# Kernel tuning notes

Hardware: AMD Instinct MI355X
Metric: run time of the kernel (lower is better)

## Reference

```python
import math
import jax, jax.numpy as jnp
from jax import lax
import numpy as np

D_MODEL = 1024
BATCH = 8
SEQ = 4096
DEPTH = 4

CTX_LEN = 256
GRID_W = 64
HEAD_DIM = 64
A_HEADS = 8
A_KV_HEADS = 2
A_GROUP = A_HEADS // A_KV_HEADS
A_WINDOW = 128
A_BLOCK = 128
B_HEADS = 4
NA_ROWS = 8
NA_COLS = 16
NA_QCOLS = 16
C_HEADS = 4
C_Q_RANK = 256
C_KV_RANK = 128
C_NOPE = 64
C_ROPE = 32
C_V = 64
C_BLOCK = 128
MIX_WIDTH = A_HEADS * HEAD_DIM + B_HEADS * HEAD_DIM + C_HEADS * C_V
IN_WIDTHS = (A_HEADS * HEAD_DIM, A_KV_HEADS * HEAD_DIM, A_KV_HEADS * HEAD_DIM,
             B_HEADS * HEAD_DIM, B_HEADS * HEAD_DIM, B_HEADS * HEAD_DIM,
             C_Q_RANK, C_KV_RANK, C_ROPE)
IN_WIDTH = (A_HEADS + 2 * A_KV_HEADS + 3 * B_HEADS) * HEAD_DIM + C_Q_RANK + C_KV_RANK + C_ROPE
D_FF = 4 * D_MODEL
N_MOD = 6
ROPE_BASE = 10000.0
EPS = 1e-6
NEG_INF = -1e30


def rmsnorm(x, g):
    xf = x.astype(jnp.float32)
    y = xf * lax.rsqrt(jnp.mean(jnp.square(xf), axis=-1, keepdims=True) + EPS)
    return (y * g.astype(jnp.float32)).astype(x.dtype)


def modulate(h, shift, scale):
    return h * (1 + scale) + shift


def split_cols(p):
    outs, off = [], 0
    for w in IN_WIDTHS:
        outs.append(p[..., off:off + w])
        off += w
    return outs


def split_heads(t, h):
    return t.reshape(*t.shape[:-1], h, t.shape[-1] // h)


def rope_1d(x, pos):
    half = x.shape[-1] // 2
    freqs = ROPE_BASE ** (-jnp.arange(half, dtype=jnp.float32) / half)
    ang = pos.astype(jnp.float32)[:, None] * freqs
    cos = jnp.cos(ang)[:, None, :].astype(x.dtype)
    sin = jnp.sin(ang)[:, None, :].astype(x.dtype)
    x1, x2 = x[..., :half], x[..., half:]
    return jnp.concatenate([x1 * cos - x2 * sin, x1 * sin + x2 * cos], axis=-1)


def axial_rope(x, row, col):
    n = x.shape[-1] // 2
    return jnp.concatenate([rope_1d(x[..., :n], row), rope_1d(x[..., n:], col)], axis=-1)


def joint_softmax(parts, sink=None):
    parts = [p.astype(jnp.float32) for p in parts]
    m = parts[0].max(axis=-1, keepdims=True)
    for p in parts[1:]:
        m = jnp.maximum(m, p.max(axis=-1, keepdims=True))
    if sink is not None:
        sink = sink.astype(jnp.float32)
        m = jnp.maximum(m, sink)
    exps = [jnp.exp(p - m) for p in parts]
    denom = exps[0].sum(axis=-1, keepdims=True)
    for e in exps[1:]:
        denom = denom + e.sum(axis=-1, keepdims=True)
    if sink is not None:
        denom = denom + jnp.exp(sink - m)
    return [e / denom for e in exps]


def dense_attention(q, k, v, sink=None):
    scale = q.shape[-1] ** -0.5
    s = jnp.einsum('bqhd,bkhd->bhqk', q, k) * scale
    (p,) = joint_softmax([s], None if sink is None else sink[:, None, None])
    return jnp.einsum('bhqk,bkhd->bqhd', p.astype(v.dtype), v)


def windowed_gqa(q, k, v, k_ctx, v_ctx, sink):
    B, S, _, d = q.shape
    nb = S // A_BLOCK
    qb = q.reshape(B, nb, A_BLOCK, A_KV_HEADS, A_GROUP, d)
    pad = ((0, 0), (A_BLOCK, A_BLOCK), (0, 0), (0, 0))

    def band(t):
        tb = jnp.pad(t, pad).reshape(B, nb + 2, A_BLOCK, A_KV_HEADS, d)
        return jnp.concatenate([tb[:, :-2], tb[:, 1:-1], tb[:, 2:]], axis=2)

    kb, vb = band(k), band(v)
    qi = np.arange(A_BLOCK)[:, None]
    ks = np.arange(3 * A_BLOCK)[None, :]
    rel = ks - A_BLOCK - qi
    kpos = (np.arange(nb)[:, None, None] - 1) * A_BLOCK + ks[None]
    mask = (np.abs(rel)[None] <= A_WINDOW) & (kpos >= 0) & (kpos < S)
    scale = d ** -0.5
    s_loc = jnp.einsum('bnqkgd,bnskd->bnkgqs', qb, kb) * scale
    s_loc = jnp.where(mask[None, :, None, None], s_loc.astype(jnp.float32), NEG_INF)
    s_ctx = jnp.einsum('bnqkgd,bckd->bnkgqc', qb, k_ctx) * scale
    p_loc, p_ctx = joint_softmax([s_loc, s_ctx], sink.reshape(A_KV_HEADS, A_GROUP)[:, :, None, None])
    o = (jnp.einsum('bnkgqs,bnskd->bnqkgd', p_loc.astype(v.dtype), vb)
         + jnp.einsum('bnkgqc,bckd->bnqkgd', p_ctx.astype(v.dtype), v_ctx))
    return o.reshape(B, S, A_HEADS * d)


def na_layout(rows):
    kr, kc = min(NA_ROWS, rows), NA_COLS
    qr, qc = math.gcd(rows, NA_ROWS), NA_QCOLS
    krb, kcb = min(qr - 1 + kr, rows), min(qc - 1 + kc, GRID_W)
    nrb, ncb = rows // qr, GRID_W // qc
    q_r = np.arange(nrb)[:, None] * qr + np.arange(qr)[None, :]
    q_c = np.arange(ncb)[:, None] * qc + np.arange(qc)[None, :]
    w_r = np.clip(q_r - kr // 2, 0, rows - kr)
    w_c = np.clip(q_c - kc // 2, 0, GRID_W - kc)
    k_r = np.minimum(w_r[:, 0], rows - krb)[:, None] + np.arange(krb)[None, :]
    k_c = np.minimum(w_c[:, 0], GRID_W - kcb)[:, None] + np.arange(kcb)[None, :]
    qr6 = q_r[:, None, :, None, None, None]
    qc6 = q_c[None, :, None, :, None, None]
    wr6 = w_r[:, None, :, None, None, None]
    wc6 = w_c[None, :, None, :, None, None]
    kr6 = k_r[:, None, None, None, :, None]
    kc6 = k_c[None, :, None, None, None, :]
    shape6 = (nrb, ncb, qr, qc, krb, kcb)

    def flat(a):
        return np.broadcast_to(a, shape6).reshape(nrb, ncb, qr * qc, krb * kcb)

    mask = flat((kr6 >= wr6) & (kr6 < wr6 + kr) & (kc6 >= wc6) & (kc6 < wc6 + kc))
    d_r = flat(np.clip(kr6 - qr6, 1 - NA_ROWS, NA_ROWS - 1) + NA_ROWS - 1)
    d_c = flat(np.clip(kc6 - qc6, 1 - NA_COLS, NA_COLS - 1) + NA_COLS - 1)
    key_tok = (k_r[:, None, :, None] * GRID_W + k_c[None, :, None, :]).reshape(nrb, ncb, krb * kcb)
    return qr, qc, nrb, ncb, mask, d_r, d_c, key_tok


def neighbourhood_attention(q, k, v, k_ctx, v_ctx, rpb):
    B, S, H, d = q.shape
    rows = S // GRID_W
    qr, qc, nrb, ncb, mask, d_r, d_c, key_tok = na_layout(rows)
    qb = q.reshape(B, nrb, qr, ncb, qc, H, d).transpose(0, 1, 3, 2, 4, 5, 6).reshape(B, nrb, ncb, qr * qc, H, d)
    kg = k[:, key_tok]
    vg = v[:, key_tok]
    scale = d ** -0.5
    bias = rpb[:, d_r, d_c].transpose(1, 2, 0, 3, 4)
    s_loc = jnp.einsum('bijqhd,bijkhd->bijhqk', qb, kg) * scale
    s_loc = jnp.where(mask[:, :, None], s_loc.astype(jnp.float32) + bias.astype(jnp.float32), NEG_INF)
    s_ctx = jnp.einsum('bijqhd,bchd->bijhqc', qb, k_ctx) * scale
    p_loc, p_ctx = joint_softmax([s_loc, s_ctx])
    o = (jnp.einsum('bijhqk,bijkhd->bijqhd', p_loc.astype(v.dtype), vg)
         + jnp.einsum('bijhqc,bchd->bijqhd', p_ctx.astype(v.dtype), v_ctx))
    o = o.reshape(B, nrb, ncb, qr, qc, H, d).transpose(0, 1, 3, 2, 4, 5, 6)
    return o.reshape(B, S, H * d)


def mla_q(cq, g, w_uq):
    q = split_heads(rmsnorm(cq, g) @ w_uq, C_HEADS)
    return q[..., :C_NOPE], q[..., C_NOPE:]


def mla_kv(ckv, g, w_ukv):
    kv = split_heads(rmsnorm(ckv, g) @ w_ukv, C_HEADS)
    return kv[..., :C_NOPE], kv[..., C_NOPE:]


def mla_latent(q_nope, q_rope, k_nope, k_rope, v, kn_ctx, kr_ctx, v_ctx):
    B, S, H, _ = q_nope.shape
    kn_all = jnp.concatenate([k_nope, kn_ctx], axis=1)
    kr_all = jnp.concatenate([k_rope, kr_ctx], axis=1)
    v_all = jnp.concatenate([v, v_ctx], axis=1)
    scale = (C_NOPE + C_ROPE) ** -0.5
    nb = S // C_BLOCK

    def block(args):
        qn, qp = args
        s = jnp.einsum('bqhd,bkhd->bhqk', qn, kn_all) + jnp.einsum('bqhr,bkr->bhqk', qp, kr_all)
        (p,) = joint_softmax([s * scale])
        return jnp.einsum('bhqk,bkhd->bqhd', p.astype(v_all.dtype), v_all)

    def to_blocks(t):
        return jnp.moveaxis(t.reshape(B, nb, C_BLOCK, *t.shape[2:]), 1, 0)

    o = lax.map(block, (to_blocks(q_nope), to_blocks(q_rope)))
    return jnp.moveaxis(o, 0, 1).reshape(B, S, H * C_V)


def sq_relu_mlp(h, w1, w2):
    return jnp.square(jax.nn.relu(h @ w1)) @ w2


def setup_inputs(seed: int = 0) -> dict:
    key = jax.random.key(seed)
    ks = jax.random.split(key, 19)

    def nrm(k, shape, s):
        return jax.random.normal(k, shape, jnp.float32) * s

    def gain(k, shape):
        return 1.0 + 0.1 * jax.random.normal(k, shape, jnp.float32)

    return {
        'x': nrm(ks[0], (BATCH, SEQ, D_MODEL), 1.0),
        'c': nrm(ks[1], (BATCH, D_MODEL), 1.0),
        'ctx': nrm(ks[2], (BATCH, CTX_LEN, D_MODEL), 1.0),
        'c_ctx': nrm(ks[3], (D_MODEL,), 1.0),
        'w_ada': nrm(ks[4], (DEPTH, D_MODEL, N_MOD * D_MODEL), 0.5 * D_MODEL ** -0.5),
        'b_ada': nrm(ks[5], (DEPTH, N_MOD * D_MODEL), 0.02),
        'norm1_g': gain(ks[6], (DEPTH, D_MODEL)),
        'norm2_g': gain(ks[7], (DEPTH, D_MODEL)),
        'w_in': nrm(ks[8], (DEPTH, D_MODEL, IN_WIDTH), D_MODEL ** -0.5),
        'attn_sink': nrm(ks[9], (DEPTH, A_HEADS), 0.5),
        'na_rpb': nrm(ks[10], (DEPTH, B_HEADS, 2 * NA_ROWS - 1, 2 * NA_COLS - 1), 0.2),
        'mla_q_norm_g': gain(ks[11], (DEPTH, C_Q_RANK)),
        'mla_w_uq': nrm(ks[12], (DEPTH, C_Q_RANK, C_HEADS * (C_NOPE + C_ROPE)), C_Q_RANK ** -0.5),
        'mla_kv_norm_g': gain(ks[13], (DEPTH, C_KV_RANK)),
        'mla_w_ukv': nrm(ks[14], (DEPTH, C_KV_RANK, C_HEADS * (C_NOPE + C_V)), C_KV_RANK ** -0.5),
        'w_out': nrm(ks[15], (DEPTH, MIX_WIDTH, D_MODEL), MIX_WIDTH ** -0.5),
        'w_mlp_in': nrm(ks[16], (DEPTH, D_MODEL, D_FF), D_MODEL ** -0.5),
        'w_mlp_out': nrm(ks[17], (DEPTH, D_FF, D_MODEL), D_FF ** -0.5),
        'final_norm_g': gain(ks[18], (D_MODEL,)),
    }


def reference(x, c, ctx, c_ctx, w_ada, b_ada, norm1_g, norm2_g, w_in, attn_sink, na_rpb,
              mla_q_norm_g, mla_w_uq, mla_kv_norm_g, mla_w_ukv, w_out, w_mlp_in, w_mlp_out,
              final_norm_g):
    B, S, _ = x.shape
    C = ctx.shape[1]
    tok = jnp.arange(S)
    row, col = tok // GRID_W, tok % GRID_W
    silu_c = jax.nn.silu(c)
    silu_cc = jax.nn.silu(c_ctx)
    for l in range(DEPTH):
        last = l == DEPTH - 1
        mod_x = jnp.split((silu_c @ w_ada[l] + b_ada[l])[:, None, :], N_MOD, axis=-1)
        mod_c = jnp.split(silu_cc @ w_ada[l] + b_ada[l], N_MOD, axis=-1)

        hx = modulate(rmsnorm(x, norm1_g[l]), mod_x[0], mod_x[1])
        hc = modulate(rmsnorm(ctx, norm1_g[l]), mod_c[0], mod_c[1])
        xa_q, xa_k, xa_v, xb_q, xb_k, xb_v, xc_q, xc_kv, xc_kr = split_cols(hx @ w_in[l])
        ca_q, ca_k, ca_v, cb_q, cb_k, cb_v, cc_q, cc_kv, cc_kr = split_cols(hc @ w_in[l])

# ... rest of the reference not shown
```

## Files before the change

### kernel.hip

```cpp
#include <hip/hip_runtime.h>
#include <hip/hip_cooperative_groups.h>
#include <cstdio>
#include <cstdint>
namespace cg = cooperative_groups;
namespace pg8 {
#define PG8_LAS __attribute__((address_space(3)))
typedef unsigned short bf16_t;
typedef short bf16x8 __attribute__((ext_vector_type(8)));
typedef float f32x4 __attribute__((ext_vector_type(4)));
typedef unsigned u32x4 __attribute__((ext_vector_type(4)));
constexpr int BM = 256, BK = 64, HALF = 128, HTB = HALF * BK * 2  , STAGE_BYTES = 8 * HTB, NXCD = 8, WGM = 8;

__host__ __device__ __forceinline__ int lds_byte(int r, int c) { const int st = (r >> 4) * 2 + (c >> 5), rr = r & 15, cc = c & 31, ob = rr * 64 + cc * 2; return st * 1024 + (ob ^ (((ob >> 9) & 1) << 5)); }
__host__ __device__ __forceinline__ void stage_rc(int b, int& R, int& C) { const int st = b / 1024, sb = b % 1024, swz = sb ^ (((sb >> 9) & 1) << 5); R = (st >> 1) * 16 + swz / 64; C = (st & 1) * 32 + (swz % 64) / 2; }
__host__ __device__ __forceinline__ int perm32(int rho) { const int n = rho >> 4, i = rho & 15; return 8 * (i >> 2) + 4 * n + (i & 3); }

struct Unit { int pm, pn, kb; };
struct Gemm { const bf16_t* A; const bf16_t* Bt; int M, N, K, ld; };

struct StaticOrder {
    int nM, nN, nwg, G, c;
    __host__ __device__ void init(int M, int N, int G_, int c_) { nM = M / BM; nN = N / BM; nwg = nM * nN; G = G_; c = c_; }
    __host__ __device__ bool next(int i, Unit& u) const {
        const long L = (long)i * G + c; if (L >= nwg) return false;
// ... 478 lines not shown
    LDS_WAIT();
}

DI void gemv9_item(const float* W, int ldw, int nvalid, int n0, const LAS float* sl, LAS float* red, const float* addb, float* out, int ldo, const int tid) {
    const int col = tid & 31, kg = tid >> 5, n = n0 + col;
    float acc[9];
#pragma unroll
    for (int mi = 0; mi < 9; ++mi) acc[mi] = 0.f;
    if (n < nvalid) {
        const float* w = W + (size_t)(kg * 64) * ldw + n;
#pragma unroll 16
        for (int k = 0; k < 64; ++k) { const float wv = w[(size_t)k * ldw];
#pragma unroll
            for (int mi = 0; mi < 9; ++mi) acc[mi] += sl[mi * 1024 + kg * 64 + k] * wv; }
    }
#pragma unroll
    for (int mi = 0; mi < 9; ++mi) red[(kg * 9 + mi) * 32 + col] = acc[mi];
    __syncthreads();
    if (tid < 288) { const int mi = tid >> 5, cq = tid & 31; float sacc = (addb && n0 + cq < nvalid) ? addb[n0 + cq] : 0.f;
#pragma unroll
        for (int g = 0; g < 16; ++g) sacc += red[(g * 9 + mi) * 32 + cq];
        out[(size_t)mi * ldo + n0 + cq] = sacc; }
    __syncthreads();
}

struct Args { const float* in[19]; float* out; unsigned char* ws; int ph_lo, ph_hi; };

DI void prologue(const Args& a, LAS unsigned char* lds, const int tid) {
    const int lane = tid & 63, wave = __builtin_amdgcn_readfirstlane(tid >> 6);
    int G = gridDim.x; asm volatile("" : "+s"(G));
    const int bx = blockIdx.x;
    unsigned char* ws = a.ws;
    {
        LAS float* sl = (LAS float*)lds;
        LAS float* red = (LAS float*)(lds + 36864);
        const float* c = a.in[1]; const float* cc = a.in[3]; const float* w_ada = a.in[4]; const float* b_ada = a.in[5];
        float* mods = (float*)(ws + WS_MODS);
        for (int idx = tid; idx < 9 * 1024; idx += NTHR) { const int mi = idx >> 10, k = idx & 1023; const float v = mi < 8 ? c[mi * 1024 + k] : cc[k]; sl[idx] = v / (1.0f + expf(-v)); }
        __syncthreads();
        for (int item = bx; item < DEPTH * 192; item += G) {
            const int l = item / 192, n0 = (item % 192) * 32;
            gemv9_item(w_ada + (size_t)l * 1024 * 6144, 6144, 6144, n0, sl, red, b_ada + l * 6144, mods + (size_t)l * 9 * 6144, 6144, tid);
        }
    }
    {
        const int gid = bx * NTHR + tid, NG = G * NTHR;
        float* tabA = (float*)(ws + WS_TAB); float* tabC = tabA + 2048;
        if (gid < 1024) { const int pos = gid >> 4, i = gid & 15; const float fr = exp2f(-(float)i * (1.0f / 16.0f) * 13.287712379549449f); const float rev = ((float)pos * fr) * 0.15915494309189535f;
            tabA[pos * 32 + i] = __builtin_amdgcn_cosf(rev); tabA[pos * 32 + 16 + i] = __builtin_amdgcn_sinf(rev); }
        else if (gid < 1536) { const int g = gid - 1024, pos = g >> 3, i = g & 7; const float fr = exp2f(-(float)i * (1.0f / 8.0f) * 13.287712379549449f); const float rev = ((float)pos * fr) * 0.15915494309189535f;
            tabC[pos * 16 + i] = __builtin_amdgcn_cosf(rev); tabC[pos * 16 + 8 + i] = __builtin_amdgcn_sinf(rev); }
        float* ssq = (float*)(ws + WS_SSQ);
        for (int i = gid; i < DEPTH * 2 * MT; i += NG) ssq[i] = 0.f;
        float* ssqx = (float*)(ws + WS_SSQX);
        for (int i = gid; i < DEPTH * 2 * MT; i += NG) ssqx[i] = 0.f;
        const u32x4 z = {0u, 0u, 0u, 0u};
        for (int i = gid; i < DEPTH * 12288; i += NG) { const int l = i / 12288, r = i % 12288; ((u32x4*)(ws + WS_W + l * WL_STRIDE + WL_IN + (size_t)INW * 1024 * 2))[r] = z; }
        for (int i = gid; i < DEPTH * 4096; i += NG) { const int l = i / 4096, r = i % 4096; ((u32x4*)(ws + WS_W + l * WL_STRIDE + WL_UQ + (size_t)384 * 256 * 2))[r] = z; }
    }
    {
        LAS float* scr = (LAS float*)(lds + wave * 16384);
        const int gw = bx * 8 + wave, NGW = G * 8;
        constexpr int I_IN = 16 * 61, I_OUT = 16 * 32, I_W1 = 16 * 128, I_W2 = 64 * 32, I_UQ = 4 * 12, I_UKV = 2 * 16, I_L = I_IN + I_OUT + I_W1 + I_W2 + I_UQ + I_UKV;
        for (int it = gw; it < DEPTH * I_L; it += NGW) {
            const int l = it / I_L; int r = it % I_L; unsigned char* wb = ws + WS_W + l * WL_STRIDE;
            if (r < I_IN) { transpose_item(a.in[8] + (size_t)l * 1024 * INW, 1024, INW, (bf16*)(wb + WL_IN), nullptr, scr, r, lane); continue; } r -= I_IN;
            if (r < I_OUT) { transpose_item(a.in[15] + (size_t)l * 1024 * 1024, 1024, 1024, (bf16*)(wb + WL_OUT), nullptr, scr, r, lane); continue; } r -= I_OUT;
            if (r < I_W1) { transpose_item(a.in[16] + (size_t)l * 1024 * 4096, 1024, 4096, (bf16*)(wb + WL_W1), nullptr, scr, r, lane); continue; } r -= I_W1;
            if (r < I_W2) { transpose_item(a.in[17] + (size_t)l * 4096 * 1024, 4096, 1024, (bf16*)(wb + WL_W2), nullptr, scr, r, lane); continue; } r -= I_W2;
            if (r < I_UQ) { transpose_item(a.in[12] + (size_t)l * 256 * 384, 256, 384, (bf16*)(wb + WL_UQ), a.in[11] + l * 256, scr, r, lane); continue; } r -= I_UQ;
            transpose_item(a.in[14] + (size_t)l * 128 * 512, 128, 512, (bf16*)(wb + WL_UKV), a.in[13] + l * 128, scr, r, lane);
        }
    }
}

DI void phase1(const Args& a, LAS unsigned char* lds, const int tid) {
    unsigned char* ws = a.ws;
    int G = gridDim.x; asm volatile("" : "+s"(G));
    const int bx = blockIdx.x;
    const float* mods = (const float*)(ws + WS_MODS);
    {
        LAS float* sl = (LAS float*)lds; LAS float* red = (LAS float*)(lds + 36864);
        float* bias1 = (float*)(ws + WS_BIAS1); float* bias4 = (float*)(ws + WS_BIAS4);
        for (int item = bx; item < DEPTH * 192; item += G) {
            const int l = item / 192, r = item % 192, which = r < 64 ? 0 : 1, tile = which ? r - 64 : r;
            const float* mv = mods + (size_t)l * 9 * 6144 + (which ? 3 : 0) * 1024;
            for (int idx = tid; idx < 9 * 1024; idx += NTHR) sl[idx] = mv[(size_t)(idx >> 10) * 6144 + (idx & 1023)];
            __syncthreads();
            if (!which) gemv9_item(a.in[8] + (size_t)l * 1024 * INW, INW, INW, tile * 32, sl, red, nullptr, bias1 + (size_t)l * 9 * 2048, 2048, tid);
            else gemv9_item(a.in[16] + (size_t)l * 1024 * DFF, DFF, DFF, tile * 32, sl, red, nullptr, bias4 + (size_t)l * 9 * 4096, 4096, tid);
        }
    }
    {
        const int lane = tid & 63, gw = bx * 8 + (tid >> 6), NGW = G * 8;
        bf16* Hn = (bf16*)(ws + WS_HN); float* ssqx = (float*)(ws + WS_SSQX); const float* g = a.in[6];
        f32x4 gg[4];
#pragma unroll
        for (int j = 0; j < 4; ++j) gg[j] = *(const GAS f32x4*)(g + 256 * j + 4 * lane);
        for (int row0 = gw; row0 < MT; row0 += 4 * NGW) {
            f32x4 v[4][4];
#pragma unroll
            for (int q = 0; q < 4; ++q) { const int row = row0 + q * NGW;
                if (row < MT) { const float* src = row < MX ? a.in[0] + (size_t)row * DM : a.in[2] + (size_t)(row - MX) * DM;
                    const GAS f32x4* xr = (const GAS f32x4*)src + lane;
#pragma unroll
                    for (int j = 0; j < 4; ++j) v[q][j] = xr[64 * j]; } }
#pragma unroll
            for (int q = 0; q < 4; ++q) { const int row = row0 + q * NGW;
                if (row < MT) { const int mi = row < MX ? (row >> 12) : 8; float s = 0.f;
#pragma unroll
                    for (int j = 0; j < 4; ++j) s += (v[q][j][0] * v[q][j][0] + v[q][j][1] * v[q][j][1]) + (v[q][j][2] * v[q][j][2] + v[q][j][3] * v[q][j][3]);
                    s = wave_sum(s);
                    if (lane == 0) ssqx[row] = s;
                    const float* mrow = mods + (size_t)mi * 6144 + 1024;
#pragma unroll
                    for (int j = 0; j < 4; ++j) { const int col = 256 * j + 4 * lane;
                        const f32x4 sc = *(const GAS f32x4*)(mrow + col);
                        st4bf(Hn + (size_t)row * DM + col, v[q][j] * (gg[j] * (sc + 1.0f))); } } }
        }
    }
}
DI void final_norm_phase(float* x, const float* g, const int tid) {
    const int lane = tid & 63, gw = blockIdx.x * 8 + (tid >> 6), NGW = gridDim.x * 8;
    f32x4 gg[4];
#pragma unroll
    for (int j = 0; j < 4; ++j) gg[j] = *(const GAS f32x4*)(g + 256 * j + 4 * lane);
    for (int row0 = gw; row0 < MX; row0 += 4 * NGW) {
        f32x4 v[4][4];
#pragma unroll
        for (int q = 0; q < 4; ++q) { const int row = row0 + q * NGW;
            if (row < MX) { const GAS f32x4* xr = (const GAS f32x4*)(x + (size_t)row * DM) + lane;
#pragma unroll
                for (int j = 0; j < 4; ++j) v[q][j] = xr[64 * j]; } }
#pragma unroll
        for (int q = 0; q < 4; ++q) { const int row = row0 + q * NGW;
            if (row < MX) { float s = 0.f;
#pragma unroll
                for (int j = 0; j < 4; ++j) s += (v[q][j][0] * v[q][j][0] + v[q][j][1] * v[q][j][1]) + (v[q][j][2] * v[q][j][2] + v[q][j][3] * v[q][j][3]);
                const float r = rsqrtf(wave_sum(s) * (1.0f / DM) + EPSN);
                GAS f32x4* xw = (GAS f32x4*)(x + (size_t)row * DM) + lane;
#pragma unroll
                for (int j = 0; j < 4; ++j) xw[64 * j] = v[q][j] * r * gg[j]; } }
    }
}

struct AttnP { const bf16 *proj, *qm, *kvm, *krr; bf16* mix; const float* sink; const float* rpb; };
constexpr int A_VS = 144, A_KB = 64 * 208, A_VB = 64 * A_VS, L_K = 0, L_V = 2 * A_KB, L_B = L_V + 2 * A_VB;

template <int TYPE> DI int key_row(int t, int j, int b, int nblk, int kr0, int kc0) {
    if (t < 4) return MX + b * 256 + t * 64 + j;
    const int tt = t - 4;
    if (TYPE == 0) return b * 4096 + (nblk - 1) * 128 + tt * 64 + j;
    if (TYPE == 1) { const int tr = tt / 3, tc = tt - 3 * tr; return b * 4096 + (kr0 + 4 * tr + (j >> 4)) * 64 + kc0 + 16 * tc + (j & 15); }
    return b * 4096 + tt * 64 + j;
}

constexpr float ATHR = 6.0f;
template <int TYPE> struct AttnCtx { int t_qi, t_h, kr0, kc0, qr, qc, wr_, wc_; };

#define AT_SB() __builtin_amdgcn_sched_barrier(0)
template <int TYPE, int NKS, int KSTR> DI void at_mfma_block(f32x16& p0, f32x16& p1, f32x16& o0, f32x16& o1, const bf16x8 (&qf)[NKS], const bf16x8 (&pf)[4], float m_,
                                                             const LAS unsigned char* kb0, const LAS unsigned char* vb, bool do_s, bool do_pv) {
    constexpr int NST = NKS + 4;
    bf16x8 fr[NST][2];
    const int first = do_s ? 0 : NKS, last = do_pv ? NST : NKS;
#define AT_LD(i_) do { if ((i_) >= first && (i_) < last) { \
        if ((i_) < NKS) { fr[i_][0] = *(const LAS bf16x8*)(kb0 + (i_) * 32); fr[i_][1] = *(const LAS bf16x8*)(kb0 + 32 * KSTR + (i_) * 32); } \
        else { const int s_ = (i_) - NKS; \
            const s16x4 l0_ = __builtin_bit_cast(s16x4, __builtin_amdgcn_ds_read_tr16_b64_v4i16((LAS s16x4*)(vb + (16 * s_) * A_VS))); \
            const s16x4 h0_ = __builtin_bit_cast(s16x4, __builtin_amdgcn_ds_read_tr16_b64_v4i16((LAS s16x4*)(vb + (16 * s_ + 8) * A_VS))); \
            const s16x4 l1_ = __builtin_bit_cast(s16x4, __builtin_amdgcn_ds_read_tr16_b64_v4i16((LAS s16x4*)(vb + (16 * s_) * A_VS + 64))); \
            const s16x4 h1_ = __builtin_bit_cast(s16x4, __builtin_amdgcn_ds_read_tr16_b64_v4i16((LAS s16x4*)(vb + (16 * s_ + 8) * A_VS + 64))); \
            fr[i_][0] = __builtin_shufflevector(l0_, h0_, 0, 1, 2, 3, 4, 5, 6, 7); fr[i_][1] = __builtin_shufflevector(l1_, h1_, 0, 1, 2, 3, 4, 5, 6, 7); } } } while (0)
    if (do_s) {
        const float nm = -m_;
#pragma unroll
        for (int i = 0; i < 16; ++i) { p0[i] = nm; p1[i] = nm; }
    }
#pragma unroll
    for (int i = 0; i < NST; ++i) {
        if (i == 0) { AT_LD(0); AT_LD(1); }
        if (i == NKS && !do_s) { AT_LD(NKS); AT_LD(NKS + 1); }
        if (i + 2 < NST) AT_LD(i + 2);
        AT_SB();
        if (i >= first && i < last) {
            if (i < NKS) { p0 = __builtin_amdgcn_mfma_f32_32x32x16_bf16(fr[i][0], qf[i < NKS ? i : 0], p0, 0, 0, 0); p1 = __builtin_amdgcn_mfma_f32_32x32x16_bf16(fr[i][1], qf[i < NKS ? i : 0], p1, 0, 0, 0); }
            else { o0 = __builtin_amdgcn_mfma_f32_32x32x16_bf16(fr[i][0], pf[i >= NKS ? i - NKS : 0], o0, 0, 0, 0); o1 = __builtin_amdgcn_mfma_f32_32x32x16_bf16(fr[i][1], pf[i >= NKS ? i - NKS : 0], o1, 0, 0, 0); }
        }
        AT_SB();
    }
#undef AT_LD
}

template <int TYPE> DI void at_valu_block(f32x16& p0, f32x16& p1, f32x16& o0, f32x16& o1, bf16x8 (&pf)[4], float& m_, float& l_, int t, bool first,
                                          int qi, int h, int kr0, int kc0, int qr, int qc, int wr_, int wc_, const LAS float* lbias) {
    if (t >= 4) {
        if (TYPE == 0) {
            const int d0 = 64 * (t - 4) - qi + 4 * h;
#pragma unroll
            for (int i = 0; i < 16; ++i) { const int e = d0 + (i & 3) + 8 * (i >> 2);
                if ((unsigned)e > 256u) p0[i] = -1e30f;
                if ((unsigned)(e + 32) > 256u) p1[i] = -1e30f; }
        } else if (TYPE == 1) {
            const int tt = t - 4, tr = tt / 3, tc = tt - 3 * tr;
            const int krb = kr0 + 4 * tr, kcb = kc0 + 16 * tc + 4 * h;
#pragma unroll
            for (int i = 0; i < 16; ++i) {
                const int kc = kcb + (i & 3) + 8 * ((i >> 2) & 1);
                const bool cv = (unsigned)(kc - wc_) < 16u;
                const int ci = kc - qc + 15;
                { const int kr = krb + (i >> 3); const bool v = cv && ((unsigned)(kr - wr_) < 8u); const int idx = v ? (kr - qr + 7) * 31 + ci : 0; const float bv = lbias[idx]; p0[i] = v ? p0[i] + bv : -1e30f; }
                { const int kr = krb + 2 + (i >> 3); const bool v = cv && ((unsigned)(kr - wr_) < 8u); const int idx = v ? (kr - qr + 7) * 31 + ci : 0; const float bv = lbias[idx]; p1[i] = v ? p1[i] + bv : -1e30f; }
            }
        }
    }
    asm volatile("s_nop 15\n\ts_nop 7" : "+v"(p0), "+v"(p1));
    float mxa = max3f(p0[0], p0[1], p1[0]), mxb = max3f(p0[2], p0[3], p1[1]); mxa = max3f(mxa, p1[2], p1[3]);
#pragma unroll
    for (int i = 4; i < 16; i += 4) { mxa = max3f(mxa, p0[i], p0[i + 1]); mxb = max3f(mxb, p0[i + 2], p0[i + 3]); mxa = max3f(mxa, p1[i], p1[i + 1]); mxb = max3f(mxb, p1[i + 2], p1[i + 3]); }
    float mx = max3f(mxa, mxb, mxb);
    mx = max3f(mx, __shfl_xor(mx, 32), mx);
    if (first || __any(mx > ATHR)) {
        const float dl = (TYPE != 0 && first) ? mx : fmaxf(mx, 0.f);
        const float alpha = fexp2(-dl);
        m_ += dl; l_ *= alpha;
#pragma unroll
        for (int i = 0; i < 16; ++i) { p0[i] -= dl; p1[i] -= dl; o0[i] *= alpha; o1[i] *= alpha; }
    }
    float ls = 0.f;
#pragma unroll
    for (int i = 0; i < 16; ++i) { p0[i] = fexp2(p0[i]); p1[i] = fexp2(p1[i]); ls += p0[i] + p1[i]; }
    l_ += ls;
#pragma unroll
    for (int s = 0; s < 4; ++s) {
        u32x4 pw;
        if (s < 2) { pw.x = cvtpk(p0[8 * s + 0], p0[8 * s + 1]); pw.y = cvtpk(p0[8 * s + 2], p0[8 * s + 3]); pw.z = cvtpk(p0[8 * s + 4], p0[8 * s + 5]); pw.w = cvtpk(p0[8 * s + 6], p0[8 * s + 7]); }
        else { const int s2 = s - 2; pw.x = cvtpk(p1[8 * s2 + 0], p1[8 * s2 + 1]); pw.y = cvtpk(p1[8 * s2 + 2], p1[8 * s2 + 3]); pw.z = cvtpk(p1[8 * s2 + 4], p1[8 * s2 + 5]); pw.w = cvtpk(p1[8 * s2 + 6], p1[8 * s2 + 7]); }
        pf[s] = __builtin_bit_cast(bf16x8, pw);
    }
}

template <int TYPE> DI void attn_unit(const AttnP& P, int uid, bool isctx, LAS unsigned char* lds, const int tid) {
    constexpr int DQK = TYPE == 2 ? 96 : 64, NKS = DQK / 16, KSTR = DQK * 2 + 16;
    const int lane = tid & 63, w = __builtin_amdgcn_readfirstlane(tid >> 6), r = lane & 31, h = lane >> 5;
    int b, hd, kvh = 0, qrow, nblk = 0, kr0 = 0, kc0 = 0, qr = 0, qc = 0, tb0 = 4, tb1 = 4;
    if (TYPE == 0) {
        int gp;
        if (!isctx) { b = uid >> 7; kvh = (uid >> 6) & 1; nblk = (uid >> 1) & 31; gp = uid & 1; qrow = b * 4096 + nblk * 128 + (w & 3) * 32 + r; tb0 = nblk == 0 ? 6 : 4; tb1 = nblk == 31 ? 8 : 10; }
        else { b = uid >> 3; kvh = (uid >> 2) & 1; gp = (uid >> 1) & 1; nblk = uid & 1; qrow = MX + b * 256 + nblk * 128 + (w & 3) * 32 + r; }
        hd = kvh * 4 + gp * 2 + (w >> 2);
    } else if (TYPE == 1) {
        if (!isctx) { b = uid >> 6; hd = (uid >> 4) & 3; const int ib = (uid >> 1) & 7, cp = uid & 1;
            qr = 8 * ib + 2 * (w & 3) + (r >> 4); qc = 16 * (2 * cp + (w >> 2)) + (r & 15); qrow = b * 4096 + qr * 64 + qc;
            kr0 = min(max(8 * ib - 4, 0), 48); kc0 = 16 * cp; tb1 = 16; }
        else { b = uid >> 2; hd = uid & 3; qrow = MX + b * 256 + w * 32 + r; }
    } else {
        if (!isctx) { b = uid >> 6; hd = (uid >> 4) & 3; qrow = b * 4096 + (uid & 15) * 256 + w * 32 + r; tb1 = 68; }
        else { b = uid >> 2; hd = uid & 3; qrow = MX + b * 256 + w * 32 + r; }
    }
    const int NTA = 4 + (tb1 - tb0);
    const bf16* qp; int ocol;
    if (TYPE == 0) { qp = P.proj + (size_t)qrow * PJS + hd * 64; ocol = hd * 64; }
    else if (TYPE == 1) { qp = P.proj + (size_t)qrow * PJS + 768 + hd * 64; ocol = 512 + hd * 64; }
    else { qp = P.qm + (size_t)qrow * 384 + hd * 96; ocol = 768 + hd * 64; }
    bf16x8 qf[NKS];
#pragma unroll
    for (int ks = 0; ks < NKS; ++ks) qf[ks] = *(const GAS bf16x8*)(qp + 16 * ks + 8 * h);

    float m_ = 0.f, l_ = 0.f;
    if (TYPE == 0) { m_ = P.sink[hd] * LOG2E; l_ = (h == 0) ? 1.f : 0.f; }
    f32x16 o0, o1, p0, p1;
#pragma unroll
    for (int i = 0; i < 16; ++i) { o0[i] = 0.f; o1[i] = 0.f; p0[i] = 0.f; p1[i] = 0.f; }
    bf16x8 pf[4];
#pragma unroll
    for (int s = 0; s < 4; ++s) pf[s] = (bf16x8){0, 0, 0, 0, 0, 0, 0, 0};

    u32x4 kreg, vreg, rreg = {0u, 0u, 0u, 0u};
    const int sj = tid >> 3, sc = tid & 7;
#define AT_TILE(it_) ((it_) < 4 ? (it_) : (it_) - 4 + tb0)
#define AT_LOADK(t) do { const int kr_ = key_row<TYPE>((t), sj, b, nblk, kr0, kc0); \
        if (TYPE == 2) { kreg = *(const GAS u32x4*)(P.kvm + (size_t)kr_ * 512 + hd * 128 + sc * 8); \
            if (tid < 256) { const int kr2_ = key_row<TYPE>((t), tid >> 2, b, nblk, kr0, kc0); rreg = *(const GAS u32x4*)(P.krr + (size_t)kr2_ * 32 + (tid & 3) * 8); } } \
        else kreg = *(const GAS u32x4*)(P.proj + (size_t)kr_ * PJS + (TYPE == 0 ? 512 + kvh * 64 : 1024 + hd * 64) + sc * 8); } while (0)
#define AT_LOADV(t) do { const int kr_ = key_row<TYPE>((t), sj, b, nblk, kr0, kc0); \
        if (TYPE == 2) vreg = *(const GAS u32x4*)(P.kvm + (size_t)kr_ * 512 + hd * 128 + 64 + sc * 8); \
        else vreg = *(const GAS u32x4*)(P.proj + (size_t)kr_ * PJS + (TYPE == 0 ? 640 + kvh * 64 : 1280 + hd * 64) + sc * 8); } while (0)
#define AT_STOREK(bi) do { *(LAS u32x4*)(lds + L_K + (bi) * A_KB + sj * KSTR + sc * 16) = kreg; \
        if (TYPE == 2) { if (tid < 256) *(LAS u32x4*)(lds + L_K + (bi) * A_KB + (tid >> 2) * KSTR + 128 + (tid & 3) * 16) = rreg; } } while (0)
#define AT_STOREV(bi) do { *(LAS u32x4*)(lds + L_V + (bi) * A_VB + sj * A_VS + sc * 16) = vreg; } while (0)
    AT_LOADK(0);
    __syncthreads();
    LAS float* lbias = (LAS float*)(lds + L_B);
    if (TYPE == 1 && !isctx) { if (tid < 465) lbias[tid] = ((const GAS float*)P.rpb)[hd * 465 + tid] * LOG2E; }
    AT_STOREK(0);
    AT_LOADK(AT_TILE(1)); AT_LOADV(0);
    __syncthreads();
    const int q4 = (lane & 15) >> 2, p4 = lane & 3, blk = (lane >> 4) & 1;
    const int voff = L_V + (4 * h + q4) * A_VS + (16 * blk + 4 * p4) * 2;
    const int koff = L_K + r * KSTR + 16 * h;
    const int wr_ = min(max(qr - 4, 0), 56), wc_ = min(max(qc - 8, 0), 48);
    const int qi = (w & 3) * 32 + r;
    const bool grp1 = (w >> 2) != 0;

#define AT_STAGE(it) do { if ((it) + 1 < NTA) AT_STOREK(((it) + 1) & 1); AT_STOREV((it) & 1); \
        if ((it) + 2 < NTA) AT_LOADK(AT_TILE((it) + 2)); if ((it) + 1 < NTA) AT_LOADV(AT_TILE((it) + 1)); __syncthreads(); } while (0)
    if (!grp1) {
        for (int it = 0; it < NTA; ++it) {
            const int t = AT_TILE(it);
            const LAS unsigned char* kb0 = lds + (it & 1) * A_KB + koff;
            const LAS unsigned char* vb = lds + ((it + 1) & 1) * A_VB + voff;
            at_mfma_block<TYPE, NKS, KSTR>(p0, p1, o0, o1, qf, pf, m_, kb0, vb, true, it > 0);
            at_valu_block<TYPE>(p0, p1, o0, o1, pf, m_, l_, t, it == 0, qi, h, kr0, kc0, qr, qc, wr_, wc_, lbias);
            AT_STAGE(it);
        }
        const LAS unsigned char* vb = lds + ((NTA - 1) & 1) * A_VB + voff;
        at_mfma_block<TYPE, NKS, KSTR>(p0, p1, o0, o1, qf, pf, m_, vb, vb, false, true);
    } else {
        for (int it = 0; it < NTA; ++it) {
            const int tp = AT_TILE(it - 1);
            const LAS unsigned char* kb0 = lds + (it & 1) * A_KB + koff;
            const LAS unsigned char* vb = lds + ((it + 1) & 1) * A_VB + voff;
            if (it > 0) at_valu_block<TYPE>(p0, p1, o0, o1, pf, m_, l_, tp, it == 1, qi, h, kr0, kc0, qr, qc, wr_, wc_, lbias);
            at_mfma_block<TYPE, NKS, KSTR>(p0, p1, o0, o1, qf, pf, m_, kb0, vb, true, it > 0);
            AT_STAGE(it);
        }
        const LAS unsigned char* vb = lds + ((NTA - 1) & 1) * A_VB + voff;
        at_valu_block<TYPE>(p0, p1, o0, o1, pf, m_, l_, AT_TILE(NTA - 1), false, qi, h, kr0, kc0, qr, qc, wr_, wc_, lbias);
        at_mfma_block<TYPE, NKS, KSTR>(p0, p1, o0, o1, qf, pf, m_, vb, vb, false, true);
    }
#undef AT_STAGE
#undef AT_LOADK
#undef AT_LOADV
#undef AT_STOREK
#undef AT_STOREV
#undef AT_TILE
    const float lt = l_ + __shfl_xor(l_, 32), inv = 1.0f / lt;
    bf16* op = P.mix + (size_t)qrow * DM + ocol + 4 * h;
#pragma unroll
    for (int g = 0; g < 4; ++g) {
        const f32x4 v0 = {o0[4 * g] * inv, o0[4 * g + 1] * inv, o0[4 * g + 2] * inv, o0[4 * g + 3] * inv};
        const f32x4 v1 = {o1[4 * g] * inv, o1[4 * g + 1] * inv, o1[4 * g + 2] * inv, o1[4 * g + 3] * inv};
        st4bf(op + 8 * g, v0); st4bf(op + 32 + 8 * g, v1);
    }
}

DI void attn_phase(const AttnP& P, bool last, LAS unsigned char* lds, const int tid_in) {
    const int G = gridDim.x, bx = blockIdx.x;
    const int vcu = (G % 8 == 0) ? (bx % 8) * (G / 8) + bx / 8 : bx;
    const int NU = 2048 + (last ? 0 : 128);
    for (int u = vcu; u < NU; u += G) {
        int tid = tid_in; asm volatile("" : "+v"(tid));
        if (u < 512) attn_unit<2>(P, u, false, lds, tid);
        else if (u < 1024) attn_unit<1>(P, u - 512, false, lds, tid);
        else if (u < 2048) attn_unit<0>(P, u - 1024, false, lds, tid);
        else if (u < 2080) attn_unit<2>(P, u - 2048, true, lds, tid);
        else if (u < 2112) attn_unit<1>(P, u - 2080, true, lds, tid);
        else attn_unit<0>(P, u - 2112, true, lds, tid);
    }
}

#define XB_TMO      128
#define XB_XCNT(j)  (256  + 64 * (j))
#define XB_XSUB(j)  (1280 + 64 * (j))
#define XB_XGEN(j)  (2304 + 64 * (j))
#define XB_TOP      3328
#define XB_TOPGEN   3392
#define XCD_BAR_WORDS 3456
#define XB_SPIN_CAP (1u << 18)

__device__ __forceinline__ unsigned xb_ld(unsigned* p)              { return __hip_atomic_load(p, __ATOMIC_RELAXED, __HIP_MEMORY_SCOPE_AGENT); }
__device__ __forceinline__ unsigned xb_add(unsigned* p, unsigned v) { return __hip_atomic_fetch_add(p, v, __ATOMIC_RELAXED, __HIP_MEMORY_SCOPE_AGENT); }
__device__ __forceinline__ unsigned xb_xcc_id() { return (unsigned)__builtin_amdgcn_s_getreg((3 << 11) | 20) & 0xFu; }
#define XB_SPIN(cond, bar) do { unsigned _sp = 0; while (cond) { __builtin_amdgcn_s_sleep(1); \
    if ((++_sp & 255u) == 0u) { if (xb_ld(&(bar)[XB_TMO])) break; if (_sp > XB_SPIN_CAP) { atomicAdd(&(bar)[XB_TMO], 1u); break; } } } } while (0)

struct XcdBarrier {
    unsigned* bar; unsigned x;
    volatile LAS unsigned* st;
};

__device__ __forceinline__ XcdBarrier xcd_barrier_post(unsigned* bar, volatile LAS unsigned* st) {
    XcdBarrier b; b.bar = bar; b.x = xb_xcc_id(); b.st = st;
    if (threadIdx.x == 0) (void)xb_add(&bar[XB_XCNT(b.x)], 1u);
    return b;
}
__device__ __forceinline__ void xcd_barrier_complete(unsigned* bar, unsigned x, unsigned& nloc, unsigned& nx) {
    const unsigned G = gridDim.x * gridDim.y * gridDim.z;
    unsigned sum, cnt, mine, sp = 0u;
    for (;;) {
        sum = 0u; cnt = 0u; mine = 0u;
#pragma unroll
        for (unsigned j = 0; j < 16; ++j) { const unsigned c = xb_ld(&bar[XB_XCNT(j)]); sum += c; cnt += (c > 0u) ? 1u : 0u; mine = (j == x) ? c : mine; }
        if (sum == G) break;
        __builtin_amdgcn_s_sleep(1);
        if ((++sp & 255u) == 0u) { if (xb_ld(&bar[XB_TMO])) break; if (sp > XB_SPIN_CAP) { atomicAdd(&bar[XB_TMO], 1u); break; } }
    }
    nloc = mine > 0u ? mine : 1u; nx = cnt > 0u ? cnt : 1u;
}

__device__ __forceinline__ void xcd_barrier(const XcdBarrier& b) {
    asm volatile("s_waitcnt vmcnt(0)" ::: "memory");
    __syncthreads();
    if (threadIdx.x == 0) {
        unsigned* bar = b.bar;
        __builtin_amdgcn_s_waitcnt(0);
        unsigned nloc = b.st[0], nx = b.st[1];
        if (nloc == 0u) { xcd_barrier_complete(bar, b.x, nloc, nx); b.st[0] = nloc; b.st[1] = nx; }
        const unsigned old = xb_add(&bar[XB_XSUB(b.x)], 1u);
        const unsigned gen = old / nloc;
        if (old + 1u == (gen + 1u) * nloc) {
            __builtin_amdgcn_fence(__ATOMIC_RELEASE, "agent");
            asm volatile("s_waitcnt vmcnt(0)" ::: "memory");
            const unsigned og = xb_add(&bar[XB_TOP], 1u);
            const unsigned tg = og / nx;
            if (og + 1u == (tg + 1u) * nx) xb_add(&bar[XB_TOPGEN], 1u);
            else XB_SPIN(xb_ld(&bar[XB_TOPGEN]) == tg, bar);
            __builtin_amdgcn_fence(__ATOMIC_ACQUIRE, "agent");
            xb_add(&bar[XB_XGEN(b.x)], 1u);
            asm volatile("s_waitcnt vmcnt(0)" ::: "memory");
        } else {
            XB_SPIN(xb_ld(&bar[XB_XGEN(b.x)]) == gen, bar);
            __builtin_amdgcn_fence(__ATOMIC_ACQUIRE, "agent");
            asm volatile("s_waitcnt vmcnt(0)" ::: "memory");
        }
    }
    __syncthreads();
}

constexpr int NPH = 3 + 6 * DEPTH;
__global__ void __launch_bounds__(NTHR) mk_fwd(Args a) {
    extern __shared__ __attribute__((aligned(16))) unsigned char lds_raw[];
    LAS unsigned char* lds = (LAS unsigned char*)lds_raw;
    const int G = gridDim.x, bx = blockIdx.x;
    const int ph_lo = a.ph_lo, ph_hi = a.ph_hi;
    volatile LAS unsigned* bst = (volatile LAS unsigned*)(lds + 131072);
    if (threadIdx.x < 2) bst[threadIdx.x] = 0u;
    __syncthreads();
    XcdBarrier xbar; xbar.bar = (unsigned*)(a.ws + WS_BAR); xbar.x = 0; xbar.st = bst;
    if (!MK_PER_PHASE) xbar = xcd_barrier_post((unsigned*)(a.ws + WS_BAR), bst);

    for (int ph = ph_lo; ph < ph_hi;) {
        int tid = threadIdx.x; asm volatile("" : "+v"(tid));
        unsigned char* ws = a.ws; asm volatile("" : "+s"(ws));
        float* mods = (float*)(ws + WS_MODS);
        const float* tabA = (const float*)(ws + WS_TAB); const float* tabC = tabA + 2048;
        float* Xc = (float*)(ws + WS_XC);
        bf16* Hn = (bf16*)(ws + WS_HN); bf16* H1 = (bf16*)(ws + WS_H1);
        bf16* proj = (bf16*)(ws + WS_PROJ); bf16* cqb = (bf16*)(ws + WS_CQ); bf16* ckvb = (bf16*)(ws + WS_CKV);
        bf16* qm = (bf16*)(ws + WS_QM); bf16* kvm = (bf16*)(ws + WS_KVM); bf16* krr = (bf16*)(ws + WS_KRR); bf16* mix = (bf16*)(ws + WS_MIX);

        if (ph == 0) prologue(a, lds, tid);
        else if (ph == 1) phase1(a, lds, tid);
        else if (ph == NPH - 1) final_norm_phase(a.out, a.in[18], tid);
        else {
            const int l = (ph - 2) / 6, s = (ph - 2) - 6 * l; const bool last = (l == DEPTH - 1);
            unsigned char* wb = ws + WS_W + (size_t)l * WL_STRIDE;
            const float* mods_l = mods + (size_t)l * 9 * 6144;
            float* ssq_q = (float*)(ws + WS_SSQ) + (size_t)l * 2 * MT; float* ssq_kv = ssq_q + MT;
            float* ssqx1 = (float*)(ws + WS_SSQX) + (size_t)l * 2 * MT; float* ssqx2 = ssqx1 + MT;
            const float* xsrc = (l == 0) ? a.in[0] : a.out;
            const float* csrc = (l == 0) ? a.in[2] : Xc;
            float* part = (float*)(ws + WS_PART);
            if (s == 0) {
                if (l > 0) {
                    const float* mods_p = mods + (size_t)(l - 1) * 9 * 6144;
                    ctx_finish(part, 8, Xc, Xc, mods_p + 5 * 1024 + 8 * 6144, Hn, ssqx1, a.in[6] + l * DM, mods_l + 1 * 1024 + 8 * 6144, tid);
                    xcd_barrier(xbar);
                }
                pg8::Gemm g{Hn, (const bf16*)(wb + WL_IN), MT, 2048, DM, DM}; pg8::StaticOrder S; S.init(MT, 2048, G, bx);
                EpiInProj E{proj, cqb, ckvb, krr, ssq_q, ssq_kv, tabA, tabC, ssqx1, (const float*)(ws + WS_BIAS1) + (size_t)l * 9 * 2048};
                pg8::gemm_phase<EpiInProj, pg8::StaticOrder, true, true>(lds, g, S, E, tid);
            } else if (s == 1) {
                { int Kq = 256; asm volatile("" : "+s"(Kq)); pg8::Gemm g{cqb, (const bf16*)(wb + WL_UQ), MT, 512, Kq, Kq}; pg8::StaticOrder S; S.init(MT, 512, G, bx);
                  EpiUQ E{qm, ssq_q, tabC}; pg8::gemm_phase<EpiUQ, pg8::StaticOrder, true, true>(lds, g, S, E, tid); }
                { int Kk = 128; asm volatile("" : "+s"(Kk)); pg8::Gemm g{ckvb, (const bf16*)(wb + WL_UKV), MT, 512, Kk, Kk}; pg8::StaticOrder S; S.init(MT, 512, G, (bx + G / 2) % G);
                  EpiUKV E{kvm, ssq_kv}; pg8::gemm_phase<EpiUKV, pg8::StaticOrder, true, true>(lds, g, S, E, tid); }
            } else if (s == 2) {
                AttnP P{proj, qm, kvm, krr, mix, a.in[9] + l * 8, a.in[10] + l * 4 * 465};
                attn_phase(P, last, lds, tid);
            } else if (s == 3 || s == 5) {
                const bool outp = (s == 3);
                const int Kfull = outp ? DM : DFF;
                {
                    pg8::Gemm g{outp ? mix : H1, (const bf16*)(wb + (outp ? WL_OUT : WL_W2)), MX, DM, Kfull, Kfull}; pg8::StaticOrder S; S.init(MX, DM, G, bx);
                    const int ln = outp ? l : l + 1;
                    const float* mods_n = mods + (size_t)(ln < DEPTH ? ln : 0) * 9 * 6144;
                    EpiResid E{(outp ? xsrc : a.out), (outp ? csrc : Xc), a.out, Xc, mods_l + (outp ? 2 : 5) * 1024, Hn,
                               outp ? ssqx2 : ssqx1 + (size_t)2 * MT, (outp ? a.in[7] : a.in[6]) + (ln < DEPTH ? ln : 0) * DM, mods_n + (outp ? 4 : 1) * 1024, (outp || !last) ? 1 : 0};
                    pg8::gemm_phase<EpiResid, pg8::StaticOrder, true, true>(lds, g, S, E, tid);
                }
                if (!last) {
                    int Ks = Kfull / 8; asm volatile("" : "+s"(Ks));
                    pg8::Gemm g{outp ? mix : H1, (const bf16*)(wb + (outp ? WL_OUT : WL_W2)), MT, DM, Ks, Kfull}; SplitOrder S; S.init(G, (bx + G / 2) % G, 8, Ks);
                    EpiPartial E{part, Ks * 2};
                    pg8::gemm_phase<EpiPartial, SplitOrder, true, true>(lds, g, S, E, tid);
                }
            } else {
                const int Mr = last ? MX : MT;
                if (!last) {
                    ctx_finish(part, 8, csrc, Xc, mods_l + 2 * 1024 + 8 * 6144, Hn, ssqx2, a.in[7] + l * DM, mods_l + 4 * 1024 + 8 * 6144, tid);
                    xcd_barrier(xbar);
                }
                pg8::Gemm g{Hn, (const bf16*)(wb + WL_W1), Mr, DFF, DM, DM}; pg8::StaticOrder S; S.init(Mr, DFF, G, bx);
                EpiRelu2 E{H1, ssqx2, (const float*)(ws + WS_BIAS4) + (size_t)l * 9 * 4096}; pg8::gemm_phase<EpiRelu2, pg8::StaticOrder, true, true>(lds, g, S, E, tid);
            }
        }
// ... 32 lines not shown
```

Baseline: 5.935 ms.

## Split neighbourhood attention key window per half-block to shrink column tiles

Adds a new attention variant (TYPE 3) for the 2-D neighbourhood-attention heads. Each half of the workgroup (4 waves, 16 query columns) now stages its own narrower key window of 32 columns in a separate LDS region, instead of sharing a 48-column window. This cuts the key tiles per unit from 12 to 8, removing masked QK and PV MFMA work. In exchange, LDS use doubles, each thread issues twice the global loads per tile, and the MFMA fragment prefetch depth drops to one for this variant.

```diff
diff --git a/kernel.hip b/kernel.hip
--- a/kernel.hip
+++ b/kernel.hip
@@ -654,6 +654,7 @@
     const int tt = t - 4;
     if (TYPE == 0) return b * 4096 + (nblk - 1) * 128 + tt * 64 + j;
     if (TYPE == 1) { const int tr = tt / 3, tc = tt - 3 * tr; return b * 4096 + (kr0 + 4 * tr + (j >> 4)) * 64 + kc0 + 16 * tc + (j & 15); }
+    if (TYPE == 3) { const int tr = tt >> 1, tc = tt & 1; return b * 4096 + (kr0 + 4 * tr + (j >> 4)) * 64 + kc0 + 16 * tc + (j & 15); }
     return b * 4096 + tt * 64 + j;
 }
 
@@ -663,7 +664,7 @@
 #define AT_SB() __builtin_amdgcn_sched_barrier(0)
 template <int TYPE, int NKS, int KSTR> DI void at_mfma_block(f32x16& p0, f32x16& p1, f32x16& o0, f32x16& o1, const bf16x8 (&qf)[NKS], const bf16x8 (&pf)[4], float m_,
                                                              const LAS unsigned char* kb0, const LAS unsigned char* vb, bool do_s, bool do_pv) {
-    constexpr int NST = NKS + 4;
+    constexpr int NST = NKS + 4, PD = (TYPE == 3) ? 1 : 2;
     bf16x8 fr[NST][2];
     const int first = do_s ? 0 : NKS, last = do_pv ? NST : NKS;
 #define AT_LD(i_) do { if ((i_) >= first && (i_) < last) { \
@@ -681,9 +682,8 @@
     }
 #pragma unroll
     for (int i = 0; i < NST; ++i) {
-        if (i == 0) { AT_LD(0); AT_LD(1); }
-        if (i == NKS && !do_s) { AT_LD(NKS); AT_LD(NKS + 1); }
-        if (i + 2 < NST) AT_LD(i + 2);
+        if (i == 0) { AT_LD(0); if (PD > 1) AT_LD(1); }
+        if (i + PD < NST) AT_LD(i + PD);
         AT_SB();
         if (i >= first && i < last) {
             if (i < NKS) { p0 = __builtin_amdgcn_mfma_f32_32x32x16_bf16(fr[i][0], qf[i < NKS ? i : 0], p0, 0, 0, 0); p1 = __builtin_amdgcn_mfma_f32_32x32x16_bf16(fr[i][1], qf[i < NKS ? i : 0], p1, 0, 0, 0); }
@@ -703,8 +703,8 @@
             for (int i = 0; i < 16; ++i) { const int e = d0 + (i & 3) + 8 * (i >> 2);
                 if ((unsigned)e > 256u) p0[i] = -1e30f;
                 if ((unsigned)(e + 32) > 256u) p1[i] = -1e30f; }
-        } else if (TYPE == 1) {
-            const int tt = t - 4, tr = tt / 3, tc = tt - 3 * tr;
+        } else if (TYPE == 1 || TYPE == 3) {
+            const int tt = t - 4, tr = (TYPE == 3) ? (tt >> 1) : tt / 3, tc = (TYPE == 3) ? (tt & 1) : tt - 3 * tr;
             const int krb = kr0 + 4 * tr, kcb = kc0 + 16 * tc + 4 * h;
 #pragma unroll
             for (int i = 0; i < 16; ++i) {
@@ -751,10 +751,12 @@
         if (!isctx) { b = uid >> 7; kvh = (uid >> 6) & 1; nblk = (uid >> 1) & 31; gp = uid & 1; qrow = b * 4096 + nblk * 128 + (w & 3) * 32 + r; tb0 = nblk == 0 ? 6 : 4; tb1 = nblk == 31 ? 8 : 10; }
         else { b = uid >> 3; kvh = (uid >> 2) & 1; gp = (uid >> 1) & 1; nblk = uid & 1; qrow = MX + b * 256 + nblk * 128 + (w & 3) * 32 + r; }
         hd = kvh * 4 + gp * 2 + (w >> 2);
-    } else if (TYPE == 1) {
+    } else if (TYPE == 1 || TYPE == 3) {
         if (!isctx) { b = uid >> 6; hd = (uid >> 4) & 3; const int ib = (uid >> 1) & 7, cp = uid & 1;
             qr = 8 * ib + 2 * (w & 3) + (r >> 4); qc = 16 * (2 * cp + (w >> 2)) + (r & 15); qrow = b * 4096 + qr * 64 + qc;
-            kr0 = min(max(8 * ib - 4, 0), 48); kc0 = 16 * cp; tb1 = 16; }
+            kr0 = min(max(8 * ib - 4, 0), 48);
+            if (TYPE == 3) { kc0 = min(max(16 * (2 * cp + (w >> 2)) - 8, 0), 32); tb1 = 12; }
+            else { kc0 = 16 * cp; tb1 = 16; } }
         else { b = uid >> 2; hd = uid & 3; qrow = MX + b * 256 + w * 32 + r; }
     } else {
         if (!isctx) { b = uid >> 6; hd = (uid >> 4) & 3; qrow = b * 4096 + (uid & 15) * 256 + w * 32 + r; tb1 = 68; }
@@ -763,7 +765,7 @@
     const int NTA = 4 + (tb1 - tb0);
     const bf16* qp; int ocol;
     if (TYPE == 0) { qp = P.proj + (size_t)qrow * PJS + hd * 64; ocol = hd * 64; }
-    else if (TYPE == 1) { qp = P.proj + (size_t)qrow * PJS + 768 + hd * 64; ocol = 512 + hd * 64; }
+    else if (TYPE == 1 || TYPE == 3) { qp = P.proj + (size_t)qrow * PJS + 768 + hd * 64; ocol = 512 + hd * 64; }
     else { qp = P.qm + (size_t)qrow * 384 + hd * 96; ocol = 768 + hd * 64; }
     bf16x8 qf[NKS];
 #pragma unroll
@@ -778,29 +780,35 @@
 #pragma unroll
     for (int s = 0; s < 4; ++s) pf[s] = (bf16x8){0, 0, 0, 0, 0, 0, 0, 0};
 
-    u32x4 kreg, vreg, rreg = {0u, 0u, 0u, 0u};
-    const int sj = tid >> 3, sc = tid & 7;
+    u32x4 kreg, vreg, rreg = {0u, 0u, 0u, 0u}, kreg2, vreg2;
+    constexpr int A_HALF = 2 * A_KB + 2 * A_VB;
+    const int HB = (TYPE == 3) ? (w >> 2) * A_HALF : 0;
+    const int sj = (TYPE == 3) ? ((tid & 255) >> 3) : (tid >> 3), sc = tid & 7;
 #define AT_TILE(it_) ((it_) < 4 ? (it_) : (it_) - 4 + tb0)
 #define AT_LOADK(t) do { const int kr_ = key_row<TYPE>((t), sj, b, nblk, kr0, kc0); \
         if (TYPE == 2) { kreg = *(const GAS u32x4*)(P.kvm + (size_t)kr_ * 512 + hd * 128 + sc * 8); \
             if (tid < 256) { const int kr2_ = key_row<TYPE>((t), tid >> 2, b, nblk, kr0, kc0); rreg = *(const GAS u32x4*)(P.krr + (size_t)kr2_ * 32 + (tid & 3) * 8); } } \
-        else kreg = *(const GAS u32x4*)(P.proj + (size_t)kr_ * PJS + (TYPE == 0 ? 512 + kvh * 64 : 1024 + hd * 64) + sc * 8); } while (0)
+        else { kreg = *(const GAS u32x4*)(P.proj + (size_t)kr_ * PJS + (TYPE == 0 ? 512 + kvh * 64 : 1024 + hd * 64) + sc * 8); \
+            if (TYPE == 3) { const int kr2_ = key_row<TYPE>((t), sj + 32, b, nblk, kr0, kc0); kreg2 = *(const GAS u32x4*)(P.proj + (size_t)kr2_ * PJS + 1024 + hd * 64 + sc * 8); } } } while (0)
 #define AT_LOADV(t) do { const int kr_ = key_row<TYPE>((t), sj, b, nblk, kr0, kc0); \
         if (TYPE == 2) vreg = *(const GAS u32x4*)(P.kvm + (size_t)kr_ * 512 + hd * 128 + 64 + sc * 8); \
-        else vreg = *(const GAS u32x4*)(P.proj + (size_t)kr_ * PJS + (TYPE == 0 ? 640 + kvh * 64 : 1280 + hd * 64) + sc * 8); } while (0)
-#define AT_STOREK(bi) do { *(LAS u32x4*)(lds + L_K + (bi) * A_KB + sj * KSTR + sc * 16) = kreg; \
+        else { vreg = *(const GAS u32x4*)(P.proj + (size_t)kr_ * PJS + (TYPE == 0 ? 640 + kvh * 64 : 1280 + hd * 64) + sc * 8); \
+            if (TYPE == 3) { const int kr2_ = key_row<TYPE>((t), sj + 32, b, nblk, kr0, kc0); vreg2 = *(const GAS u32x4*)(P.proj + (size_t)kr2_ * PJS + 1280 + hd * 64 + sc * 8); } } } while (0)
+#define AT_STOREK(bi) do { *(LAS u32x4*)(lds + HB + L_K + (bi) * A_KB + sj * KSTR + sc * 16) = kreg; \
+        if (TYPE == 3) *(LAS u32x4*)(lds + HB + L_K + (bi) * A_KB + (sj + 32) * KSTR + sc * 16) = kreg2; \
         if (TYPE == 2) { if (tid < 256) *(LAS u32x4*)(lds + L_K + (bi) * A_KB + (tid >> 2) * KSTR + 128 + (tid & 3) * 16) = rreg; } } while (0)
-#define AT_STOREV(bi) do { *(LAS u32x4*)(lds + L_V + (bi) * A_VB + sj * A_VS + sc * 16) = vreg; } while (0)
+#define AT_STOREV(bi) do { *(LAS u32x4*)(lds + HB + L_V + (bi) * A_VB + sj * A_VS + sc * 16) = vreg; \
+        if (TYPE == 3) *(LAS u32x4*)(lds + HB + L_V + (bi) * A_VB + (sj + 32) * A_VS + sc * 16) = vreg2; } while (0)
     AT_LOADK(0);
     __syncthreads();
-    LAS float* lbias = (LAS float*)(lds + L_B);
-    if (TYPE == 1 && !isctx) { if (tid < 465) lbias[tid] = ((const GAS float*)P.rpb)[hd * 465 + tid] * LOG2E; }
+    LAS float* lbias = (LAS float*)(lds + (TYPE == 3 ? 2 * A_HALF : L_B));
+    if ((TYPE == 1 || TYPE == 3) && !isctx) { if (tid < 465) lbias[tid] = ((const GAS float*)P.rpb)[hd * 465 + tid] * LOG2E; }
     AT_STOREK(0);
     AT_LOADK(AT_TILE(1)); AT_LOADV(0);
     __syncthreads();
     const int q4 = (lane & 15) >> 2, p4 = lane & 3, blk = (lane >> 4) & 1;
-    const int voff = L_V + (4 * h + q4) * A_VS + (16 * blk + 4 * p4) * 2;
-    const int koff = L_K + r * KSTR + 16 * h;
+    const int voff = HB + L_V + (4 * h + q4) * A_VS + (16 * blk + 4 * p4) * 2;
+    const int koff = HB + L_K + r * KSTR + 16 * h;
     const int wr_ = min(max(qr - 4, 0), 56), wc_ = min(max(qc - 8, 0), 48);
     const int qi = (w & 3) * 32 + r;
     const bool grp1 = (w >> 2) != 0;
@@ -854,7 +862,7 @@
     for (int u = vcu; u < NU; u += G) {
         int tid = tid_in; asm volatile("" : "+v"(tid));
         if (u < 512) attn_unit<2>(P, u, false, lds, tid);
-        else if (u < 1024) attn_unit<1>(P, u - 512, false, lds, tid);
+        else if (u < 1024) attn_unit<3>(P, u - 512, false, lds, tid);
         else if (u < 2048) attn_unit<0>(P, u - 1024, false, lds, tid);
         else if (u < 2080) attn_unit<2>(P, u - 2048, true, lds, tid);
         else if (u < 2112) attn_unit<1>(P, u - 2080, true, lds, tid);
```

Result: no change. 5.896 ms (-0.7%).
